# Kernel optimization log

Measured on AMD Instinct MI355X. Metric: run time of the kernel, lower is better.

The kernel has to match this reference:

```python
import math
import jax
import jax.numpy as jnp
from jax import lax
import numpy as np

D_MODEL = 1024
BATCH = 32
SEQ = 2048
DEPTH = 2

CTX_LEN = 256
GRID_W = 64

GLA_HEADS = 6
GLA_DK = 32
GLA_DV = 64
GLA_GATE_RANK = 16
GLA_TAU = 16.0
GLA_CHUNK = 64
NAT_HEADS = 4
NAT_DH = 64
NAT_WIN_R = 8
NAT_WIN_C = 16
RW_HEADS = 6
RW_DH = 64
RW_DECAY_RANK = 64
RW_A_RANK = 64
RW_GATE_RANK = 128
RW_GN_EPS = 64e-5
RW_DECAY_SCALE = math.exp(-0.5)

ROPE_BASE = 10000.0
LN_EPS = 1e-5

GLA_QK = GLA_HEADS * GLA_DK
GLA_V = GLA_HEADS * GLA_DV
NAT_W = NAT_HEADS * NAT_DH
RW_W = RW_HEADS * RW_DH
MIX_WIDTH = GLA_V + NAT_W + RW_W
FFN_HIDDEN = ((8 * D_MODEL + 3 * 256 - 1) // (3 * 256)) * 256

GLA_SIZES = (GLA_QK, GLA_QK, GLA_V, GLA_V, 2 * GLA_GATE_RANK)
NAT_SIZES = (NAT_W, NAT_W, NAT_W)
RW_SIZES = (RW_W, RW_W, RW_W, 2 * RW_DECAY_RANK, 2 * RW_A_RANK, RW_GATE_RANK)
GLA_COLS = 2 * GLA_QK + 2 * GLA_V + 2 * GLA_GATE_RANK
NAT_COLS = 3 * NAT_W
RW_COLS = 3 * RW_W + 2 * RW_DECAY_RANK + 2 * RW_A_RANK + RW_GATE_RANK
IN_COLS = GLA_COLS + NAT_COLS + RW_COLS


def split_cols(t, sizes):
    return jnp.split(t, [int(s) for s in np.cumsum(sizes)[:-1]], axis=-1)


def layer_norm(x, w, b):
    xf = x.astype(jnp.float32)
    mu = jnp.mean(xf, axis=-1, keepdims=True)
    var = jnp.mean(jnp.square(xf - mu), axis=-1, keepdims=True)
    return (xf - mu) * lax.rsqrt(var + LN_EPS) * w.astype(jnp.float32) + b.astype(jnp.float32)


def rms_norm(x, w):
    xf = x.astype(jnp.float32)
    return xf * lax.rsqrt(jnp.mean(jnp.square(xf), axis=-1, keepdims=True) + LN_EPS) * w.astype(jnp.float32)


def group_norm_heads(x, w, b):
    xf = x.astype(jnp.float32)
    mu = jnp.mean(xf, axis=-1, keepdims=True)
    var = jnp.mean(jnp.square(xf - mu), axis=-1, keepdims=True)
    y = (xf - mu) * lax.rsqrt(var + RW_GN_EPS)
    return y * w.reshape(RW_HEADS, RW_DH).astype(jnp.float32) + b.reshape(RW_HEADS, RW_DH).astype(jnp.float32)


def ada_modulation(cvec, w_mod, b_mod):
    m = jax.nn.silu(cvec) @ w_mod + b_mod
    return jnp.split(m, 6, axis=-1)


def axial_rope_tables(n_tok, dim):
    t = jnp.arange(n_tok, dtype=jnp.int32)
    row = (t // GRID_W).astype(jnp.float32)
    col = (t % GRID_W).astype(jnp.float32)
    n_freq = dim // 4
    inv = ROPE_BASE ** (-jnp.arange(n_freq, dtype=jnp.float32) / n_freq)
    ang = jnp.concatenate([row[:, None] * inv, col[:, None] * inv], axis=-1)
    return jnp.cos(ang), jnp.sin(ang)


def apply_rope(x, cos, sin):
    xf = x.astype(jnp.float32)
    x1, x2 = xf[..., 0::2], xf[..., 1::2]
    c, s = cos[:, None, :], sin[:, None, :]
    return jnp.stack([x1 * c - x2 * s, x1 * s + x2 * c], axis=-1).reshape(x.shape)


def gla_chunked(q, k, v, logd, s0, with_out=True):
    B, H, L, DK = q.shape
    DV = v.shape[-1]
    C = GLA_CHUNK
    N = L // C
    q, k, v = (t.astype(jnp.float32).reshape(B, H, N, C, t.shape[-1]) for t in (q, k, v))
    b = jnp.cumsum(logd.astype(jnp.float32).reshape(B, H, N, C, DK), axis=3)
    b_last = b[:, :, :, -1]
    chunk_kv = jnp.einsum('bhnck,bhncv->bhnkv', k * jnp.exp(b_last[:, :, :, None] - b), v)

    def step(S, inp):
        dec, kv = inp
        return dec[..., None] * S + kv, S

    s_final, s_start = lax.scan(step, s0, (jnp.moveaxis(jnp.exp(b_last), 2, 0), jnp.moveaxis(chunk_kv, 2, 0)))
    if not with_out:
        return None, s_final
    q_e = q * jnp.exp(b)
    k_e = k * jnp.exp(-b)
    lower = jnp.tril(jnp.ones((C, C), dtype=bool))
    att = jnp.where(lower, jnp.einsum('bhnik,bhnjk->bhnij', q_e, k_e), 0.0)
    o = (jnp.einsum('bhnij,bhnjv->bhniv', att, v)
         + jnp.einsum('bhnik,bhnkv->bhniv', q_e, jnp.moveaxis(s_start, 0, 2)))
    return o.reshape(B, H, L, DV), s_final


def gla_two_way(q, k, v, logd2, s0f, s0b, with_out=True):
    of, sf = gla_chunked(q, k, v, logd2[0], s0f, with_out)
    rev = lambda t: jnp.flip(t, axis=2)
    ob, sb = gla_chunked(rev(q), rev(k), rev(v), rev(logd2[1]), s0b, with_out)
    o = of + rev(ob) if with_out else None
    return o, sf, sb


def gla_group(parts_l, parts_c, gate_up, gate_b, norm_w, rope, ctx_out):
    def prep(parts, rope_tab):
        q, k, v, g, dn = parts
        B, L, _ = q.shape
        q = q.reshape(B, L, GLA_HEADS, GLA_DK)
        k = k.reshape(B, L, GLA_HEADS, GLA_DK)
        if rope_tab is not None:
            q = apply_rope(q, *rope_tab)
            k = apply_rope(k, *rope_tab)
        z = jnp.einsum('blgr,grk->gblk', dn.reshape(B, L, 2, GLA_GATE_RANK), gate_up) + gate_b[:, None, None, :]
        logd = jax.nn.log_sigmoid(z.astype(jnp.float32)) / GLA_TAU
        logd = logd.reshape(2, B, L, GLA_HEADS, GLA_DK).transpose(0, 1, 3, 2, 4)
        bhld = lambda t: jnp.swapaxes(t, 1, 2)
        return (bhld(q) * GLA_DK ** -0.5, bhld(k), bhld(v.reshape(B, L, GLA_HEADS, GLA_DV)), logd, g)

    def readout(o, g):
        o = jnp.swapaxes(o, 1, 2)
        B, L = o.shape[:2]
        gate = jax.nn.silu(g.reshape(B, L, GLA_HEADS, GLA_DV).astype(jnp.float32))
        return (rms_norm(o, norm_w) * gate).reshape(B, L, GLA_V)

    qc, kc, vc, dc, gc = prep(parts_c, None)
    s0 = jnp.zeros((qc.shape[0], GLA_HEADS, GLA_DK, GLA_DV), jnp.float32)
    oc, sf, sb = gla_two_way(qc, kc, vc, dc, s0, s0, ctx_out)
    ql, kl, vl, dl, gl = prep(parts_l, rope)
    ol, _, _ = gla_two_way(ql, kl, vl, dl, sf, sb)
    return readout(ol, gl), (readout(oc, gc) if ctx_out else None)


def nat_group(parts_l, parts_c, rpb, ctx_out):
    ql, kl, vl = (t.reshape(t.shape[0], t.shape[1], NAT_HEADS, NAT_DH) for t in parts_l)
    qc, kc, vc = (t.reshape(t.shape[0], t.shape[1], NAT_HEADS, NAT_DH) for t in parts_c)
    B, L = ql.shape[:2]
    R = L // GRID_W
    KR = min(NAT_WIN_R, R)
    KC = NAT_WIN_C
    scale = NAT_DH ** -0.5
    r_idx = jnp.arange(R)
    rows = jnp.clip(r_idx - KR // 2, 0, R - KR)[:, None] + jnp.arange(KR)[None, :]
    cq = jnp.arange(GRID_W)
    col0 = jnp.clip(cq - KC // 2, 0, GRID_W - KC)
    in_win = (cq[None, :] >= col0[:, None]) & (cq[None, :] < col0[:, None] + KC)
    dr = rows - r_idx[:, None] + NAT_WIN_R - 1
    dc = jnp.clip(cq[None, :] - cq[:, None], -(KC - 1), KC - 1) + KC - 1
    bias = rpb[:, dr][:, :, :, dc].transpose(0, 1, 3, 2, 4)

    qg = ql.reshape(B, R, GRID_W, NAT_HEADS, NAT_DH)
    kg = kl.reshape(B, R, GRID_W, NAT_HEADS, NAT_DH)[:, rows]
    vg = vl.reshape(B, R, GRID_W, NAT_HEADS, NAT_DH)[:, rows]
    s_loc = jnp.einsum('brqhd,brkwhd->bhrqkw', qg, kg).astype(jnp.float32) * scale + bias
    s_loc = jnp.where(in_win[:, None, :], s_loc, -jnp.inf)
    s_ctx = jnp.einsum('brqhd,bchd->bhrqc', qg, kc).astype(jnp.float32) * scale
    n_loc = KR * GRID_W
    s = jnp.concatenate([s_loc.reshape(B, NAT_HEADS, R, GRID_W, n_loc), s_ctx], axis=-1)
    p = jax.nn.softmax(s, axis=-1)
    p_loc = p[..., :n_loc].reshape(B, NAT_HEADS, R, GRID_W, KR, GRID_W)
    o = (jnp.einsum('bhrqkw,brkwhd->brqhd', p_loc, vg.astype(jnp.float32))
         + jnp.einsum('bhrqc,bchd->brqhd', p[..., n_loc:], vc.astype(jnp.float32)))
    out_l = o.reshape(B, L, NAT_W)
    if not ctx_out:
        return out_l, None
    sc = jnp.einsum('bihd,bjhd->bhij', qc, kc).astype(jnp.float32) * scale
    oc = jnp.einsum('bhij,bjhd->bihd', jax.nn.softmax(sc, axis=-1), vc.astype(jnp.float32))
    return out_l, oc.reshape(B, qc.shape[1], NAT_W)


def centred_shift(y, mu):
    pad = jnp.pad(y, ((0, 0), (1, 1), (0, 0)))
    return y + (0.5 * (pad[:, :-2] + pad[:, 2:]) - y) * mu


def rwkv7_scan(r, w, k, v, kk, a, s0):
    def step(S, inp):
        r_t, w_t, k_t, v_t, kk_t, a_t = inp
        sa = jnp.einsum('bhvk,bhk->bhv', S, -kk_t)
        S = (S * w_t[:, :, None, :] + sa[..., None] * (kk_t * a_t)[:, :, None, :]
             + v_t[..., None] * k_t[:, :, None, :])
        return S, jnp.einsum('bhvk,bhk->bhv', S, r_t)

    s_final, o = lax.scan(step, s0, tuple(jnp.moveaxis(t, 1, 0) for t in (r, w, k, v, kk, a)))
    return jnp.moveaxis(o, 0, 1), s_final


def rwkv_group(P_l, P_c, mu, w0, wd2, a0, wa2, wg2, k_k, k_a, r_k, gn_w, gn_b, ctx_out):
    def heads(t):
        return t.reshape(t.shape[:-1] + (RW_HEADS, RW_DH)).astype(jnp.float32)

    def prep(P):
        y = centred_shift(P, mu)
        r, k, v, dd, ad, gd = split_cols(y, RW_SIZES)
        B, L, _ = r.shape
        d = w0[:, None, None] + jnp.einsum('blgr,grc->gblc', jnp.tanh(dd.reshape(B, L, 2, RW_DECAY_RANK)), wd2)
        w = jnp.exp(-RW_DECAY_SCALE * jax.nn.sigmoid(d.astype(jnp.float32)))
        a = jax.nn.sigmoid((a0[:, None, None] + jnp.einsum('blgr,grc->gblc', ad.reshape(B, L, 2, RW_A_RANK), wa2)).astype(jnp.float32))
        g = jax.nn.sigmoid(gd) @ wg2
        kk = heads(k * k_k)
        kk = kk * lax.rsqrt(jnp.sum(kk * kk, axis=-1, keepdims=True) + 1e-12)
        kmod = k[None].astype(jnp.float32) * (1.0 + (a - 1.0) * k_a)
        return heads(r), heads(w), heads(kmod), heads(v), kk, heads(a), g

    def two_way(st, s0f, s0b):
        r, w, k, v, kk, a, _ = st
        of, sf = rwkv7_scan(r, w[0], k[0], v, kk, a[0], s0f)
        rev = lambda t: jnp.flip(t, axis=1)
        ob, sb = rwkv7_scan(rev(r), rev(w[1]), rev(k[1]), rev(v), rev(kk), rev(a[1]), s0b)
        return of + rev(ob), sf, sb

    def readout(o, st):
        r, _, k, v, _, _, g = st
        B, L = o.shape[:2]
# ... rest of the reference not shown
```

## Files before the change

### kernel.hip

```cpp
#include <hip/hip_runtime.h>
#include <hip/hip_cooperative_groups.h>
#include <cstdio>
#include <cstdint>
namespace cg = cooperative_groups;
namespace pg8 {
#define PG8_LAS __attribute__((address_space(3)))
typedef unsigned short bf16_t;
typedef short bf16x8 __attribute__((ext_vector_type(8)));
typedef float f32x4 __attribute__((ext_vector_type(4)));
typedef unsigned u32x4 __attribute__((ext_vector_type(4)));
constexpr int BM = 256, BK = 64, HALF = 128, HTB = HALF * BK * 2  , STAGE_BYTES = 8 * HTB, NXCD = 8, WGM = 8;

__host__ __device__ __forceinline__ int lds_byte(int r, int c) { const int st = (r >> 4) * 2 + (c >> 5), rr = r & 15, cc = c & 31, ob = rr * 64 + cc * 2; return st * 1024 + (ob ^ (((ob >> 9) & 1) << 5)); }
__host__ __device__ __forceinline__ void stage_rc(int b, int& R, int& C) { const int st = b / 1024, sb = b % 1024, swz = sb ^ (((sb >> 9) & 1) << 5); R = (st >> 1) * 16 + swz / 64; C = (st & 1) * 32 + (swz % 64) / 2; }
__host__ __device__ __forceinline__ int perm32(int rho) { const int n = rho >> 4, i = rho & 15; return 8 * (i >> 2) + 4 * n + (i & 3); }

struct Unit { int pm, pn; };
struct Gemm { const bf16_t* A; const bf16_t* Bt; int M, N, K; };

struct StaticOrder {
    int nM, nN, nwg, G, c;
    __host__ __device__ void init(int M, int N, int G_, int c_) { nM = M / BM; nN = N / BM; nwg = nM * nN; G = G_; c = c_; }
    __host__ __device__ bool next(int i, Unit& u) const {
        const long L = (long)i * G + c; if (L >= nwg) return false;
// ... 207 lines not shown
    PG8_WAIT_V(0);
    if constexpr (!ALIGN_EPI) { if (wr == 0) PG8_BAR; }
    PG8_BAR;
    if constexpr (Epi::AFTER_DRAIN) { E.fused(acc, cur, wr, wc, fr, fq, lds, wid, lane); S.done(cur); }
#undef PG8_SA
#undef PG8_SB
#undef PG8_STAGE
#undef PG8_LDA
#undef PG8_LDB
#undef PG8_MMA
#undef PG8_WAIT_V
#undef PG8_WAIT_L
#undef PG8_BAR
#undef PG8_SCHED
}
}

#define DI __device__ __forceinline__
#define LAS __attribute__((address_space(3)))
using pg8::bf16_t; using pg8::bf16x8; using pg8::f32x4; using pg8::u32x4; using pg8::cvtpk; using pg8::sigm;
typedef float f32x2 __attribute__((ext_vector_type(2)));
typedef unsigned u32x2 __attribute__((ext_vector_type(2)));

#ifndef NAT_GLA_PCT
#define NAT_GLA_PCT 0
#endif
#ifndef MIXMASK
#define MIXMASK 3
#endif
#ifndef ROLEMASK
#define ROLEMASK 15
#endif
#ifndef PHMASK
#define PHMASK 0xffff
#endif
constexpr int NTHR = 512, NWAVE = 8, LDS_BYTES = 147456;
constexpr int D = 1024, NB = 32, SL = 2048, CL = 256, ML = NB * SL, MC = NB * CL, MT = ML + MC;
constexpr int INC = 3488, PLD = 3584, FH = 2816, LOLD = 1920;
constexpr int C_GQ = 0, C_GK = 192, C_GV = 384, C_GG = 768, C_GDN = 1152;
constexpr int C_NQ = 1184, C_NK = 1440, C_NV = 1696;
constexpr int C_RW = 1952;
constexpr size_t OFF_WIN = 0, OFF_WOUT = 7340032, OFF_W13 = 9437184, OFF_W2 = 20971520, OFF_BT2 = 26738688, WLB = 28311552;
constexpr size_t WS_MOD = 2 * WLB, WS_ROPE = WS_MOD + 1622016, WS_BON = WS_ROPE + 262144, WS_VT = WS_BON + 3538944, WS_AY = WS_VT + 37748736,
                 WS_PB = WS_AY + 150994944, WS_LO = WS_PB + 528482304, WS_BAR = WS_LO + 283115520, WS_END = WS_BAR + 16384;

struct Params { const float* in[29]; float* out; unsigned char* ws; };
enum { I_X = 0, I_C, I_CTX, I_CCTX, I_WMOD, I_BMOD, I_WIN, I_GUP, I_GB, I_GNW, I_RPB, I_MU, I_W0, I_WD2, I_A0, I_WA2, I_WG2, I_KK, I_KA, I_RK, I_GNWT, I_GNB,
       I_WOUT, I_LN1W, I_LN1B, I_W13, I_W2, I_LN2W, I_LN2B };

DI const float* pin(const Params& p, int i) { asm volatile("" : "+s"(i)); return p.in[i]; }
DI float bf2f(bf16_t h) { return __uint_as_float(((unsigned)h) << 16); }
DI float bflo(unsigned u) { return __uint_as_float(u << 16); }
DI float bfhi(unsigned u) { return __uint_as_float(u & 0xffff0000u); }
DI bf16_t f2bf(float f) { return (bf16_t)(cvtpk(f, 0.f) & 0xffffu); }
DI float shx(float v, int m, int lane) { return __int_as_float(__builtin_amdgcn_ds_bpermute((lane ^ m) << 2, __float_as_int(v))); }
#define DPPF(v, ctrl) __int_as_float(__builtin_amdgcn_mov_dpp(__float_as_int(v), (ctrl), 0xf, 0xf, true))
DI float sum4(float v) { v += DPPF(v, 0xB1); v += DPPF(v, 0x4E); return v; }
DI float sum8(float v) { v = sum4(v); v += DPPF(v, 0x141); return v; }
DI float sum16(float v) { v = sum8(v); v += DPPF(v, 0x140); return v; }
DI float x16_sum(float x) { const auto r = __builtin_amdgcn_permlane16_swap(__float_as_uint(x), __float_as_uint(x), false, false); return __uint_as_float(r[0]) + __uint_as_float(r[1]); }
DI float x32_sum(float x) { const auto r = __builtin_amdgcn_permlane32_swap(__float_as_uint(x), __float_as_uint(x), false, false); return __uint_as_float(r[0]) + __uint_as_float(r[1]); }
DI float x16_max(float x) { const auto r = __builtin_amdgcn_permlane16_swap(__float_as_uint(x), __float_as_uint(x), false, false); return fmaxf(__uint_as_float(r[0]), __uint_as_float(r[1])); }
DI float x32_max(float x) { const auto r = __builtin_amdgcn_permlane32_swap(__float_as_uint(x), __float_as_uint(x), false, false); return fmaxf(__uint_as_float(r[0]), __uint_as_float(r[1])); }
// ... 48 lines not shown
            for (int kk = 0; kk < 128; ++kk) { const int k = wave * 128 + kk; const float w = wp[(size_t)k * 6144];
#pragma unroll
                for (int bi = 0; bi < 33; ++bi) acc[bi] += sc[k * 33 + bi] * w; }
            for (int w = 0; w < NWAVE; ++w) {
                if (wave == w) {
#pragma unroll
                    for (int bi = 0; bi < 33; ++bi) { if (w == 0) part[bi * 64 + lane] = acc[bi]; else part[bi * 64 + lane] += acc[bi]; } }
                __syncthreads();
            }
            for (int i = tid; i < 33 * 64; i += NTHR) { const int bi = i >> 6, n = i & 63; MOD[(size_t)(l * 33 + bi) * 6144 + n0 + n] = part[i] + pin(p, I_BMOD)[l * 6144 + n0 + n]; }
            __syncthreads();
        }
        __syncthreads();
    }
    const int gw = blockIdx.x * NWAVE + wave, NGW = gridDim.x * NWAVE;
    const int gt = blockIdx.x * NTHR + tid, NGT = gridDim.x * NTHR;
    {
        LAS float* scr = (LAS float*)(lds + wave * 8448);
        constexpr int IT_IN = 16 * 109, IT_OUT = 16 * 32, IT_13 = 16 * 176, IT_2 = 44 * 32, IT_L = IT_IN + IT_OUT + IT_13 + IT_2;
        for (int it = gw; it < 2 * IT_L; it += NGW) {
            const int l = it / IT_L; int r = it % IT_L;
            unsigned char* wl = ws + (size_t)l * WLB;
            if (r < IT_IN) { const int kb = r / 109, nb = r % 109;
                transpose_item(pin(p, I_WIN) + (size_t)l * 1024 * INC, INC, (bf16_t*)(wl + OFF_WIN), 1024, (size_t)nb * 32, kb * 64, nb * 32, scr, lane); continue; }
            r -= IT_IN;
            if (r < IT_OUT) { const int kb = r / 32, nb = r % 32;
                transpose_item(pin(p, I_WOUT) + (size_t)l * 1024 * 1024, 1024, (bf16_t*)(wl + OFF_WOUT), 1024, (size_t)nb * 32, kb * 64, nb * 32, scr, lane); continue; }
            r -= IT_OUT;
            if (r < IT_13) { const int kb = r / 176, nb = r % 176; const int n0 = nb * 32;
                const int j = n0 < FH ? n0 : n0 - FH; const size_t drow = (size_t)(256 * (j / 128) + (n0 < FH ? 0 : 128) + (j % 128));
                transpose_item(pin(p, I_W13) + (size_t)l * 1024 * 2 * FH, 2 * FH, (bf16_t*)(wl + OFF_W13), 1024, drow, kb * 64, n0, scr, lane); continue; }
            r -= IT_13;
            { const int kb = r / 32, nb = r % 32;
                transpose_item(pin(p, I_W2) + (size_t)l * FH * 1024, 1024, (bf16_t*)(wl + OFF_W2), FH, (size_t)nb * 32, kb * 64, nb * 32, scr, lane); }
        }
    }
    for (int i = gt; i < 2 * 96 * 1024; i += NGT) { const int l = i / (96 * 1024), r = i % (96 * 1024); ((bf16_t*)(ws + (size_t)l * WLB + OFF_WIN))[(size_t)INC * 1024 + r] = 0; }
    for (int i = gt; i < 2 * 2048 * 384; i += NGT) {
        const int l = i / (2048 * 384), r = i % (2048 * 384), n = r / 384, k = r % 384;
        float v = 0.f;
        if (n < 1536) { const int g = n / 768, h = (n % 768) / 128, which = (n % 128) / 64, ch = n % 64, c = h * 64 + ch;
            const int kb = which ? 128 + 64 * g : 64 * g;
            if (k >= kb && k < kb + 64) v = (which ? pin(p, I_WA2) : pin(p, I_WD2))[((size_t)(l * 2 + g) * 64 + (k - kb)) * 384 + c]; }
        else if (n < 1920) { if (k >= 256) v = pin(p, I_WG2)[((size_t)l * 128 + (k - 256)) * 384 + (n - 1536)]; }
        ((bf16_t*)(ws + (size_t)l * WLB + OFF_BT2))[r] = f2bf(v);
    }
    for (int i = gt; i < SL * 16; i += NGT) { const int t = i >> 4, pi = i & 15; const float pos = (float)(pi < 8 ? (t >> 6) : (t & 63));
        const float inv = powf(10000.0f, -(float)(pi & 7) * 0.125f); const float ang = pos * inv;
        float* rt = (float*)(ws + WS_ROPE) + (size_t)i * 2; rt[0] = cosf(ang); rt[1] = sinf(ang); }
}

DI void phase_modulate0(const Params& p, int lane, int wave) {
    const int gw = blockIdx.x * NWAVE + wave, NGW = gridDim.x * NWAVE;
    const float* MOD = (const float*)(p.ws + WS_MOD); bf16_t* A = (bf16_t*)(p.ws + WS_AY);
    for (int row = gw; row < MT; row += NGW) {
        const float* src = row < ML ? pin(p, I_X) + (size_t)row * D : pin(p, I_CTX) + (size_t)(row - ML) * D;
        const int bi = row < ML ? (row >> 11) : 32; const float* md = MOD + (size_t)bi * 6144;
#pragma unroll
        for (int j = 0; j < 4; ++j) { const int c = 4 * (lane + 64 * j); const f32x4 v = *(const f32x4*)(src + c), sh = *(const f32x4*)(md + c), sc = *(const f32x4*)(md + 1024 + c);
            u32x2 o; o.x = cvtpk(v[0] * (1.f + sc[0]) + sh[0], v[1] * (1.f + sc[1]) + sh[1]); o.y = cvtpk(v[2] * (1.f + sc[2]) + sh[2], v[3] * (1.f + sc[3]) + sh[3]);
            *(u32x2*)(A + (size_t)row * D + c) = o; }
    }
}
DI void phase_ln(const Params& p, int lane, int wave, int nrows, const float* lnw, const float* lnb, const float* modl, int sh_ofs, int sc_ofs, bool write_x, bool write_A) {
    const int gw = blockIdx.x * NWAVE + wave, NGW = gridDim.x * NWAVE;
    bf16_t* A = (bf16_t*)(p.ws + WS_AY); float* tc = (float*)(p.ws + WS_VT);
    f32x4 nx[4];
    if (gw < nrows) { const float* t0 = gw < ML ? p.out + (size_t)gw * D : tc + (size_t)(gw - ML) * D;
#pragma unroll
        for (int j = 0; j < 4; ++j) nx[j] = *(const f32x4*)(t0 + 4 * (lane + 64 * j)); }
    for (int row = gw; row < nrows; row += NGW) {
        const bool lat = row < ML;
        float* t = lat ? p.out + (size_t)row * D : tc + (size_t)(row - ML) * D;
        const int bi = lat ? (row >> 11) : 32;
        f32x4 v[4]; float s = 0.f;
#pragma unroll
        for (int j = 0; j < 4; ++j) { v[j] = nx[j]; s += (v[j][0] + v[j][1]) + (v[j][2] + v[j][3]); }
        { const int rn = row + NGW; if (rn < nrows) { const float* tn = rn < ML ? p.out + (size_t)rn * D : tc + (size_t)(rn - ML) * D;
#pragma unroll
            for (int j = 0; j < 4; ++j) nx[j] = *(const f32x4*)(tn + 4 * (lane + 64 * j)); } }
        const float mean = wave_sum(s, lane) * (1.f / D); float s2 = 0.f;
#pragma unroll
        for (int j = 0; j < 4; ++j) { v[j] = v[j] - mean; s2 += (v[j][0] * v[j][0] + v[j][1] * v[j][1]) + (v[j][2] * v[j][2] + v[j][3] * v[j][3]); }
        const float rstd = rsqrtf(wave_sum(s2, lane) * (1.f / D) + 1e-5f);
        const float* md = modl + (size_t)bi * 6144;
#pragma unroll
        for (int j = 0; j < 4; ++j) { const int c = 4 * (lane + 64 * j); const f32x4 w = *(const f32x4*)(lnw + c), b = *(const f32x4*)(lnb + c);
            f32x4 y; y[0] = v[j][0] * rstd * w[0] + b[0]; y[1] = v[j][1] * rstd * w[1] + b[1]; y[2] = v[j][2] * rstd * w[2] + b[2]; y[3] = v[j][3] * rstd * w[3] + b[3];
            if (write_x) *(f32x4*)(t + c) = y;
            if (write_A) { const f32x4 sh = *(const f32x4*)(md + sh_ofs + c), sc = *(const f32x4*)(md + sc_ofs + c);
                u32x2 o; o.x = cvtpk(y[0] * (1.f + sc[0]) + sh[0], y[1] * (1.f + sc[1]) + sh[1]); o.y = cvtpk(y[2] * (1.f + sc[2]) + sh[2], y[3] * (1.f + sc[3]) + sh[3]);
                *(u32x2*)(A + (size_t)row * D + c) = o; } }
    }
}

DI void phase_prep(const Params& p, int l, LAS unsigned char* lds, int lane, int wave) {
    const int gw = blockIdx.x * NWAVE + wave, NGW = gridDim.x * NWAVE;
    const bf16_t* PB = (const bf16_t*)(p.ws + WS_PB); bf16_t* A2 = (bf16_t*)(p.ws + WS_AY); bf16_t* VT = (bf16_t*)(p.ws + WS_VT);
    {
        const int j8 = lane < 48 ? 8 * lane : 0, kind = j8 >> 7;
        float mu[8];
        { const float* m = pin(p, I_MU) + (size_t)l * 1536 + 1152 + j8;
#pragma unroll
          for (int j = 0; j < 8; ++j) mu[j] = m[j]; }
        for (int row = gw; row < MT; row += NGW) {
            const bool lat = row < ML; const int t = lat ? (row & (SL - 1)) : ((row - ML) & (CL - 1)); const int Ls = lat ? SL : CL;
            const bf16_t* pr = PB + (size_t)row * PLD + C_RW + 1152 + j8;
            const u32x4 r0 = *(const u32x4*)pr, rm = *(const u32x4*)(t > 0 ? pr - PLD : pr), rp = *(const u32x4*)(t < Ls - 1 ? pr + PLD : pr);
            const float mm = t > 0 ? 0.5f : 0.f, mp = t < Ls - 1 ? 0.5f : 0.f;
            float c0[8], cm[8], cp[8], o[8];
            cvt8(r0, c0); cvt8(rm, cm); cvt8(rp, cp);
#pragma unroll
            for (int j = 0; j < 8; ++j) { const float y = c0[j] + ((mm * cm[j] + mp * cp[j]) - c0[j]) * mu[j];
// ... 268 lines not shown
        const LAS f32x4* Wn = (const LAS f32x4*)bn;
        const f32x2 vv2 = (f32x2){vv, vv};
        f32x2 oacc[4];
#pragma unroll
        for (int i = 0; i < 4; ++i) oacc[i] = (f32x2){0.f, 0.f};
#pragma unroll
        for (int gi = 0; gi < 2; ++gi) {
            const int cu = gi, nx = gi ^ 1;
#pragma unroll
            for (int j = 0; j < 4; ++j) { const LAS f32x4* Wx = gi == 0 ? W : Wn; const int i = gi == 0 ? 4 + j : j;
                U[nx][3 * j] = Wx[i]; U[nx][3 * j + 1] = Wx[8 + i]; U[nx][3 * j + 2] = Wx[16 + i]; }
            if (gi == 1) vv = bn[96 + lane];
#pragma unroll
            for (int j = 0; j < 4; ++j) { const int i = 4 * gi + j; const f32x4 a4 = U[cu][3 * j], k4 = U[cu][3 * j + 1], q4 = U[cu][3 * j + 2];
                S[2 * i] = S[2 * i] * (f32x2){a4[0], a4[1]} + vv2 * (f32x2){k4[0], k4[1]}; S[2 * i + 1] = S[2 * i + 1] * (f32x2){a4[2], a4[3]} + vv2 * (f32x2){k4[2], k4[3]};
                oacc[(2 * i) & 3] += S[2 * i] * (f32x2){q4[0], q4[1]}; oacc[(2 * i + 1) & 3] += S[2 * i + 1] * (f32x2){q4[2], q4[3]}; }
            asm volatile("" : "+v"(oacc[0]), "+v"(oacc[1]), "+v"(oacc[2]), "+v"(oacc[3]) :: "memory");
        }
        const f32x2 o2 = (oacc[0] + oacc[1]) + (oacc[2] + oacc[3]);
        int row, ts, Ls; step_row(16 * c + st, g, b, row, ts, Ls);
        { const float ov = o2[0] + o2[1]; if (!dry || ov == 1.2345e37f) AY[(size_t)row * D + g * 384 + h * 64 + lane] = f2bf(ov); }
    }
}
DI void scan_unit_rw(const Params& p, int l, int su, LAS unsigned char* lds, int tid, int lane, int wave, bool dry) {
    LAS float* RWB = (LAS float*)lds; LAS float* CSB = (LAS float*)(lds + 143616);
    __syncthreads();
    for (int i = tid; i < 2 * 384; i += NTHR) { const int sl = i / 384, r = i % 384, a = r >> 6, ch = r & 63; const int it = 2 * su + sl, hh = (it >> 1) % 6;
        float v;
        if (a < 3) v = pin(p, I_MU)[(size_t)l * 1536 + a * 384 + hh * 64 + ch];
        else v = (a == 3 ? pin(p, I_KK) : (a == 4 ? pin(p, I_KA) : pin(p, I_RK)))[(size_t)l * 384 + hh * 64 + ch];
        CSB[i] = v; }
    __syncthreads();
    if (wave < 4) {
        asm volatile("" : "+v"(lane));
        const int slot = wave >> 1, hf = wave & 1, item = 2 * su + slot;
        f32x2 S[16];
#pragma unroll
        for (int i = 0; i < 16; ++i) S[i] = (f32x2){0.f, 0.f};
        __syncthreads();
        for (int c = 0; c < NCHUNK; ++c) { rwkv_scan_chunk(p, item, c, RWB + (slot * 2 + (c & 1)) * RW_BUF, S, lane, hf, dry); __syncthreads(); }
    } else if (wave < 6) {
        asm volatile("" : "+v"(lane));
        const int slot = wave & 1, item = 2 * su + slot;
        RwRaw R; rwkv_load(p, item, 0, R, lane);
        rwkv_compute(p, item, 0, R, RWB + (slot * 2 + 0) * RW_BUF, CSB + slot * 384, lane);
        rwkv_load(p, item, 1, R, lane);
        __syncthreads();
        for (int c = 0; c < NCHUNK; ++c) {
            if (c + 1 < NCHUNK) { rwkv_compute(p, item, c + 1, R, RWB + (slot * 2 + ((c + 1) & 1)) * RW_BUF, CSB + slot * 384, lane); if (c + 2 < NCHUNK) rwkv_load(p, item, c + 2, R, lane); }
            __syncthreads(); }
    } else {
        __syncthreads();
        for (int c = 0; c < NCHUNK; ++c) __syncthreads();
    }
}
DI void scan_unit_gl(const Params& p, int l, int gu, LAS unsigned char* lds, int tid, int lane, int wave, bool dry) {
    LAS float* GLB = (LAS float*)lds; LAS float* GUB = (LAS float*)(lds + 122880);
    __syncthreads();
    for (int i = tid; i < 6 * 544; i += NTHR) { const int sl = i / 544, r = i % 544; const int it = 6 * gu + sl, gg = it & 1, hh = (it >> 1) % 6;
        GUB[i] = r < 512 ? pin(p, I_GUP)[((size_t)(l * 2 + gg) * 16 + (r >> 5)) * 192 + hh * 32 + (r & 31)] : pin(p, I_GB)[(size_t)(l * 2 + gg) * 192 + hh * 32 + (r - 512)]; }
    __syncthreads();
    if (wave < 6) {
        asm volatile("" : "+v"(lane));
        const int item = 6 * gu + wave;
        f32x2 Sg[16];
#pragma unroll
        for (int i = 0; i < 16; ++i) Sg[i] = (f32x2){0.f, 0.f};
        __syncthreads();
        for (int c = 0; c < NCHUNK; ++c) { gla_scan_chunk(p, item, c, GLB + (wave * 2 + (c & 1)) * GL_BUF, Sg, lane, dry); __syncthreads(); }
    } else {
        asm volatile("" : "+v"(lane));
        const int s0 = (wave - 6) * 3;
        GlRaw R0, R1, R2;
        gla_load(p, 6 * gu + s0, 0, R0, lane); gla_load(p, 6 * gu + s0 + 1, 0, R1, lane); gla_load(p, 6 * gu + s0 + 2, 0, R2, lane);
        gla_compute(p, 6 * gu + s0, 0, R0, GLB + ((s0) * 2) * GL_BUF, GUB + (s0) * 544, lane);
        gla_compute(p, 6 * gu + s0 + 1, 0, R1, GLB + ((s0 + 1) * 2) * GL_BUF, GUB + (s0 + 1) * 544, lane);
        gla_compute(p, 6 * gu + s0 + 2, 0, R2, GLB + ((s0 + 2) * 2) * GL_BUF, GUB + (s0 + 2) * 544, lane);
        gla_load(p, 6 * gu + s0, 1, R0, lane); gla_load(p, 6 * gu + s0 + 1, 1, R1, lane); gla_load(p, 6 * gu + s0 + 2, 1, R2, lane);
        __syncthreads();
        for (int c = 0; c < NCHUNK; ++c) {
            if (c + 1 < NCHUNK) { const int nb = (c + 1) & 1;
                gla_compute(p, 6 * gu + s0, c + 1, R0, GLB + ((s0) * 2 + nb) * GL_BUF, GUB + (s0) * 544, lane);
                gla_compute(p, 6 * gu + s0 + 1, c + 1, R1, GLB + ((s0 + 1) * 2 + nb) * GL_BUF, GUB + (s0 + 1) * 544, lane);
                gla_compute(p, 6 * gu + s0 + 2, c + 1, R2, GLB + ((s0 + 2) * 2 + nb) * GL_BUF, GUB + (s0 + 2) * 544, lane);
                if (c + 2 < NCHUNK) { gla_load(p, 6 * gu + s0, c + 2, R0, lane); gla_load(p, 6 * gu + s0 + 1, c + 2, R1, lane); gla_load(p, 6 * gu + s0 + 2, c + 2, R2, lane); } }
            __syncthreads(); }
    }
}
DI void phase_mixers(const Params& p, int l, LAS unsigned char* lds, int tid, int lane, int wave, bool dry = false, int which = 3) {
    const int G = gridDim.x, bx = blockIdx.x;
    if (which & 1) for (int u = bx; u < 256; u += G) { if (u < 192) scan_unit_rw(p, l, u, lds, tid, lane, wave, dry); else scan_unit_gl(p, l, u - 192, lds, tid, lane, wave, dry); }
    const int nnat = NB * 4 * 32 * 4, nnatc = l == 0 ? NB * 4 * 16 : 0;
    if (which & 2) {
        const int ntot = nnat + nnatc;
        int n1 = 0;
        if (G == 256 && NAT_GLA_PCT > 0) {
            n1 = (ntot * NAT_GLA_PCT / 100) & ~7;
            if (bx >= 192) for (int id = (bx - 192) * NWAVE + wave; id < n1; id += 64 * NWAVE) { if (id < nnat) nat_unit(p, l, id, false, lane); else nat_unit(p, l, id - nnat, true, lane); }
        }
        int nwv = G * NWAVE, w0v = bx * NWAVE + wave;
        if (G == 256 && NAT_GLA_PCT < 0) { nwv = 192 * NWAVE; if (bx >= 192) w0v = ntot; }
        for (int id = n1 + w0v; id < ntot; id += nwv) { if (id < nnat) nat_unit(p, l, id, false, lane); else nat_unit(p, l, id - nnat, true, lane); }
    }
}

DI void phase_readout(const Params& p, int l, int nrows, int lane, int wave) {
    const int gw = blockIdx.x * NWAVE + wave, NGW = gridDim.x * NWAVE;
    const bf16_t* PB = (const bf16_t*)(p.ws + WS_PB); bf16_t* AY = (bf16_t*)(p.ws + WS_AY);
    const float* LOf = (const float*)(p.ws + WS_LO); const bf16_t* LOb = (const bf16_t*)(p.ws + WS_LO); const float* BON = (const float*)(p.ws + WS_BON);
    const bool act = lane < 48; const int c8 = act ? 8 * lane : 0, h = c8 >> 6;
    float nw[8], gnw[8], gnb[8], mu[8];
    { const float* a = pin(p, I_GNW) + l * 64 + (c8 & 63); const float* b = pin(p, I_GNWT) + l * 384 + c8; const float* c = pin(p, I_GNB) + l * 384 + c8; const float* d = pin(p, I_MU) + (size_t)l * 1536 + 768 + c8;
#pragma unroll
      for (int j = 0; j < 8; ++j) { nw[j] = a[j]; gnw[j] = b[j]; gnb[j] = c[j]; mu[j] = d[j]; } }
    for (int row = gw; row < nrows; row += NGW) {
        const bool lat = row < ML; const int t = lat ? (row & (SL - 1)) : ((row - ML) & (CL - 1)); const int Ls = lat ? SL : CL;
        const bf16_t* pr = PB + (size_t)row * PLD; bf16_t* yr = AY + (size_t)row * D;
        const u32x4 r_of = *(const u32x4*)(yr + c8), r_ob = *(const u32x4*)(yr + 384 + c8), r_gg = *(const u32x4*)(pr + C_GG + c8);
        const u32x4 r_nat = *(const u32x4*)(yr + 768 + 8 * (lane & 31));
        const float* lf = LOf + (size_t)row * (LOLD / 2) + c8;
        const f32x4 f0 = *(const f32x4*)lf, f1 = *(const f32x4*)(lf + 4), b0 = *(const f32x4*)(lf + 384), b1 = *(const f32x4*)(lf + 388);
        const bf16_t* pv = pr + C_RW + 768 + c8;
        const u32x4 r_v0 = *(const u32x4*)pv, r_vm = *(const u32x4*)(t > 0 ? pv - PLD : pv), r_vp = *(const u32x4*)(t < Ls - 1 ? pv + PLD : pv);
        const u32x4 r_gt = *(const u32x4*)(LOb + (size_t)row * LOLD + 1536 + c8);
        const float bon = BON[(size_t)row * 12 + h] + BON[(size_t)row * 12 + 6 + h];
        const float mm = t > 0 ? 0.5f : 0.f, mp = t < Ls - 1 ? 0.5f : 0.f;
        float of[8], ob[8], gg[8], v0[8], vm[8], vp[8], gt[8];
        cvt8(r_of, of); cvt8(r_ob, ob); cvt8(r_gg, gg); cvt8(r_v0, v0); cvt8(r_vm, vm); cvt8(r_vp, vp); cvt8(r_gt, gt);
        float og[8], orw[8]; float ss = 0.f, sm = 0.f;
#pragma unroll
        for (int j = 0; j < 8; ++j) { og[j] = of[j] + ob[j]; ss += og[j] * og[j]; orw[j] = (j < 4 ? f0[j & 3] : f1[j & 3]) + (j < 4 ? b0[j & 3] : b1[j & 3]); sm += orw[j]; }
        ss = sum8(ss); sm = sum8(sm);
        const float mean = sm * (1.f / 64.f); float sq = 0.f;
#pragma unroll
        for (int j = 0; j < 8; ++j) { orw[j] -= mean; sq += orw[j] * orw[j]; }
        sq = sum8(sq);
        float e1 = 1e-5f, e2 = 64e-5f; asm volatile("" : "+v"(e1), "+v"(e2));
        const float rg = rsqrtf(ss * (1.f / 64.f) + e1), rn = rsqrtf(sq * (1.f / 64.f) + e2);
        float yg[8], yw[8];
#pragma unroll
        for (int j = 0; j < 8; ++j) { yg[j] = og[j] * rg * nw[j] * (gg[j] * sigm(gg[j]));
            const float vs = v0[j] + ((mm * vm[j] + mp * vp[j]) - v0[j]) * mu[j];
            yw[j] = (orw[j] * rn * gnw[j] + gnb[j] + bon * vs) * gt[j]; }
        asm volatile("s_waitcnt vmcnt(0)" ::: "memory");
        if (act) { u32x4 o; o.x = cvtpk(yg[0], yg[1]); o.y = cvtpk(yg[2], yg[3]); o.z = cvtpk(yg[4], yg[5]); o.w = cvtpk(yg[6], yg[7]); *(u32x4*)(yr + c8) = o;
            u32x4 w; w.x = cvtpk(yw[0], yw[1]); w.y = cvtpk(yw[2], yw[3]); w.z = cvtpk(yw[4], yw[5]); w.w = cvtpk(yw[6], yw[7]); *(u32x4*)(yr + 640 + c8) = w; }
        if (lane < 32) *(u32x4*)(yr + 384 + 8 * lane) = r_nat;
    }
}

#define XB_TMO      128
#define XB_XCNT(j)  (256  + 64 * (j))
#define XB_XSUB(j)  (1280 + 64 * (j))
#define XB_XGEN(j)  (2304 + 64 * (j))
#define XB_TOP      3328
#define XB_TOPGEN   3392
#define XCD_BAR_WORDS 3456
#define XB_SPIN_CAP (1u << 18)

__device__ __forceinline__ unsigned xb_ld(unsigned* p)              { return __hip_atomic_load(p, __ATOMIC_RELAXED, __HIP_MEMORY_SCOPE_AGENT); }
__device__ __forceinline__ unsigned xb_add(unsigned* p, unsigned v) { return __hip_atomic_fetch_add(p, v, __ATOMIC_RELAXED, __HIP_MEMORY_SCOPE_AGENT); }
__device__ __forceinline__ unsigned xb_xcc_id() { return (unsigned)__builtin_amdgcn_s_getreg((3 << 11) | 20) & 0xFu; }
#define XB_SPIN(cond, bar) do { unsigned _sp = 0; while (cond) { __builtin_amdgcn_s_sleep(1); \
    if ((++_sp & 255u) == 0u) { if (xb_ld(&(bar)[XB_TMO])) break; if (_sp > XB_SPIN_CAP) { atomicAdd(&(bar)[XB_TMO], 1u); break; } } } } while (0)

struct XcdBarrier {
    unsigned* bar; unsigned x;
    volatile LAS unsigned* st;
};

// ... 27 lines not shown
        const unsigned old = xb_add(&bar[XB_XSUB(b.x)], 1u);
        const unsigned gen = old / nloc;
        if (old + 1u == (gen + 1u) * nloc) {
            __builtin_amdgcn_fence(__ATOMIC_RELEASE, "agent");
            asm volatile("s_waitcnt vmcnt(0)" ::: "memory");
            const unsigned og = xb_add(&bar[XB_TOP], 1u);
            const unsigned tg = og / nx;
            if (og + 1u == (tg + 1u) * nx) xb_add(&bar[XB_TOPGEN], 1u);
            else XB_SPIN(xb_ld(&bar[XB_TOPGEN]) == tg, bar);
            __builtin_amdgcn_fence(__ATOMIC_ACQUIRE, "agent");
            xb_add(&bar[XB_XGEN(b.x)], 1u);
            asm volatile("s_waitcnt vmcnt(0)" ::: "memory");
        } else {
            XB_SPIN(xb_ld(&bar[XB_XGEN(b.x)]) == gen, bar);
            __builtin_amdgcn_fence(__ATOMIC_ACQUIRE, "agent");
            asm volatile("s_waitcnt vmcnt(0)" ::: "memory");
        }
    }
    __syncthreads();
}


DI void grid_sync_probe() { cg::this_grid().sync(); }
DI void run_step(const Params& p, const int step, LAS unsigned char* lds, int tid, int lane, int wave) {
    const int G = gridDim.x, bx = blockIdx.x;
    unsigned char* ws = p.ws;
    const float* MOD = (const float*)(ws + WS_MOD);
    float* TC = (float*)(ws + WS_VT);
    {
        const int l = step < 2 ? 0 : (step - 2) / 10, st = step < 2 ? -1 : (step - 2) % 10;
        unsigned char* wl = ws + (size_t)l * WLB;
        const float* modl = MOD + (size_t)l * 33 * 6144;
        const int Mff = l == 0 ? MT : ML;
        if (st == 0 || st == 2 || st == 5 || st == 7 || st == 8) {
            const bf16_t* gA = (const bf16_t*)(ws + WS_AY); const bf16_t* gB; int gM = Mff, gN = 1024, gK = 1024, mode = 2;
            bf16_t* eO = (bf16_t*)(ws + WS_PB); const float* ex = (const float*)p.out; const float* exc = (const float*)TC; int gofs = 2 * 1024;
            if (st == 0) { gB = (const bf16_t*)(wl + OFF_WIN); gM = MT; gN = PLD; mode = 0; }
            else if (st == 2) { gB = (const bf16_t*)(wl + OFF_BT2); gM = MT; gN = 2048; gK = 384; mode = 1; eO = (bf16_t*)(ws + WS_LO); }
            else if (st == 5) { gB = (const bf16_t*)(wl + OFF_WOUT); if (l == 0) { ex = pin(p, I_X); exc = pin(p, I_CTX); } }
            else if (st == 7) { gB = (const bf16_t*)(wl + OFF_W13); gN = 2 * FH; mode = 3; }
            else { gA = (const bf16_t*)(ws + WS_PB); gB = (const bf16_t*)(wl + OFF_W2); gK = FH; gofs = 5 * 1024; }
            asm volatile("" : "+s"(gK), "+s"(gM), "+s"(gN), "+s"(mode), "+s"(gofs));
            asm volatile("" : "+s"(gA), "+s"(gB), "+s"(eO), "+s"(ex), "+s"(exc));
            const pg8::Gemm g{gA, gB, gM, gN, gK};
            const pg8::EpiAny E{mode, pg8::EpiStoreBf16{eO, PLD}, pg8::EpiLora{eO, pin(p, I_W0) + (size_t)l * 768, pin(p, I_A0) + (size_t)l * 768},
                                pg8::EpiRes{ex, exc, p.out, TC, modl, gofs}, pg8::EpiSwiglu{eO}};
            pg8::StaticOrder S; S.init(g.M, g.N, G, bx);
#if defined(PROBE_GEMM)
            int nrep = (st == 0 || st == 2 || st == 7) ? 2 : 1; asm volatile("" : "+s"(nrep));
#pragma unroll 1
            for (int rep = 0; rep < nrep; ++rep) { pg8::gemm_phase<pg8::EpiAny, pg8::StaticOrder, true, true>(lds, g, S, E, tid); __syncthreads(); }
#else
            pg8::gemm_phase<pg8::EpiAny, pg8::StaticOrder, true, true>(lds, g, S, E, tid);
#endif
        }
#ifndef ONLYGEMM
        else if (step == 0) phase_prologue(p, lds, tid, lane, wave);
        else if (step == 1) phase_modulate0(p, lane, wave);
        else if (st == 1) phase_prep(p, l, lds, lane, wave);
#if defined(PROBE_MIX)
        else if (st == 3) { int nrep = 2; asm volatile("" : "+s"(nrep));
#pragma unroll 1
            for (int rep = 0; rep < nrep; ++rep) { phase_mixers(p, l, lds, tid, lane, wave, rep + 1 < nrep, rep + 1 < nrep ? PROBE_MIX : 3); __syncthreads(); grid_sync_probe(); } }
#else
        else if (st == 3) phase_mixers(p, l, lds, tid, lane, wave);
#endif
        else if (st == 4) phase_readout(p, l, Mff, lane, wave);
        else if (st == 6) phase_ln(p, lane, wave, Mff, pin(p, I_LN1W) + l * 1024, pin(p, I_LN1B) + l * 1024, modl, 3 * 1024, 4 * 1024, true, true);
        else {
            if (l == 0) phase_ln(p, lane, wave, MT, pin(p, I_LN2W), pin(p, I_LN2B), MOD + (size_t)33 * 6144, 0, 1024, true, true);
            else phase_ln(p, lane, wave, ML, pin(p, I_LN2W) + 1024, pin(p, I_LN2B) + 1024, modl, 0, 1024, true, false);
        }
#endif
    }
}
#ifdef MULTI_LAUNCH
template <int STEP> __global__ void __launch_bounds__(NTHR, 2) k_step(Params p) {
    extern __shared__ __attribute__((aligned(16))) unsigned char smem[];
    const int tid = threadIdx.x, lane = tid & 63, wave = __builtin_amdgcn_readfirstlane(tid >> 6);
    run_step(p, STEP, (LAS unsigned char*)smem, tid, lane, wave);
}
template <int STEP> static void launch_steps(const Params& p, int grid, hipStream_t stream) {
    static bool attr_done = false;
    if (!attr_done) { (void)hipFuncSetAttribute((const void*)k_step<STEP>, hipFuncAttributeMaxDynamicSharedMemorySize, LDS_BYTES); attr_done = true; }
    hipLaunchKernelGGL(k_step<STEP>, dim3(grid), dim3(NTHR), LDS_BYTES, stream, p);
    if constexpr (STEP + 1 < 22) launch_steps<STEP + 1>(p, grid, stream);
}
#else
__global__ void __launch_bounds__(NTHR, 2) hybrid_fwd(Params p) {
    extern __shared__ __attribute__((aligned(16))) unsigned char smem[];
    LAS unsigned char* lds = (LAS unsigned char*)smem;
    cg::grid_group grid = cg::this_grid();
    const int wave0 = __builtin_amdgcn_readfirstlane((int)threadIdx.x >> 6);
    volatile LAS unsigned* MISC = (volatile LAS unsigned*)(lds + LDS_BYTES - 64);
#if defined(PROBE_REPEAT)
    bool repeated = false;
#endif
#pragma unroll 1
    for (int step = 0; step < 22; ++step) {
        unsigned msk = ~0u; int wave_ = wave0;
        asm volatile("" : "+s"(msk), "+s"(wave_));
        const int lane_ = (int)__builtin_amdgcn_mbcnt_hi(msk, __builtin_amdgcn_mbcnt_lo(msk, 0u));
        const int tid_ = wave_ * 64 + lane_;
        const int stepu = __builtin_amdgcn_readfirstlane(step);
        run_step(p, stepu, lds, tid_, lane_, wave_);
        XcdBarrier bar; bar.bar = (unsigned*)(p.ws + WS_BAR); bar.x = xb_xcc_id(); bar.st = MISC;
        if (stepu == 0) {
            if (tid_ < 2) MISC[tid_] = 0u;
            if (tid_ == 0) (void)xb_add(&bar.bar[XB_XCNT(bar.x)], 1u);
            grid.sync();
        } else if (stepu != 21) xcd_barrier(bar, tid_);
#if defined(PROBE_REPEAT)
        { const int st_ = step < 2 ? -1 : (step - 2) % 10; const bool rep_ok = ((PROBE_REPEAT & 1) && (st_ == 0 || st_ == 2 || st_ == 7)) || ((PROBE_REPEAT & 2) && st_ == 1) || ((PROBE_REPEAT & 4) && step == 0) || ((PROBE_REPEAT & 8) && step == 1);
          if (rep_ok && !repeated) { repeated = true; --step; } else repeated = false; }
#endif
    }
}
#endif

extern "C" void kernel_launch(void* const* d_in, const int* in_sizes, int n_in, void* d_out, int out_size, void* d_ws, size_t ws_size, hipStream_t stream) {
    static int grid = 0;
    if (grid == 0) {
        int dev = 0, cus = 0, per_cu = 0;
        if (n_in != 29 || ws_size < WS_END) { fprintf(stderr, "kernel_launch: unexpected n_in %d / ws_size %zu (need %zu)\n", n_in, ws_size, (size_t)WS_END); }
        hipGetDevice(&dev);
        hipDeviceGetAttribute(&cus, hipDeviceAttributeMultiprocessorCount, dev);
#ifndef MULTI_LAUNCH
        if (hipFuncSetAttribute((const void*)hybrid_fwd, hipFuncAttributeMaxDynamicSharedMemorySize, LDS_BYTES) != hipSuccess) fprintf(stderr, "kernel_launch: hipFuncSetAttribute failed\n");
        if (hipOccupancyMaxActiveBlocksPerMultiprocessor(&per_cu, (const void*)hybrid_fwd, NTHR, LDS_BYTES) != hipSuccess || per_cu < 1) { fprintf(stderr, "kernel_launch: occupancy query gave %d\n", per_cu); per_cu = 1; }
#endif
        (void)hipGetLastError();
        grid = cus > 0 ? cus : 256;
    }
    Params p{};
// ... 12 lines not shown
```

Before: 9.268 ms.

## Overlap NAT attention with RWKV scan via idle waves and LDS flag handshakes

Swaps the per-chunk __syncthreads between the RWKV scan waves and the producer waves for LDS flag counters, so producers and consumers can run ahead of each other in a double-buffered pipeline. The two waves that used to sit idle during the RWKV scan now run a share of the neighbourhood-attention units, and the remaining NAT work is spread over the whole grid afterwards. The input-projection weight columns are reordered so the NAT block comes first (GLA columns shift after it), which changes the GEMM output layout. Dry-run store guards are added to the LN and readout phases for probing. Spin-waits on LDS flags add a risk of stalls or hangs if the ordering is wrong.

```diff
diff --git a/kernel.hip b/kernel.hip
--- a/kernel.hip
+++ b/kernel.hip
@@ -253,8 +253,8 @@
 typedef float f32x2 __attribute__((ext_vector_type(2)));
 typedef unsigned u32x2 __attribute__((ext_vector_type(2)));
 
-#ifndef NAT_GLA_PCT
-#define NAT_GLA_PCT 0
+#ifndef NAT_IN
+#define NAT_IN 24
 #endif
 #ifndef MIXMASK
 #define MIXMASK 3
@@ -268,8 +268,8 @@
 constexpr int NTHR = 512, NWAVE = 8, LDS_BYTES = 147456;
 constexpr int D = 1024, NB = 32, SL = 2048, CL = 256, ML = NB * SL, MC = NB * CL, MT = ML + MC;
 constexpr int INC = 3488, PLD = 3584, FH = 2816, LOLD = 1920;
-constexpr int C_GQ = 0, C_GK = 192, C_GV = 384, C_GG = 768, C_GDN = 1152;
-constexpr int C_NQ = 1184, C_NK = 1440, C_NV = 1696;
+constexpr int C_NQ = 0, C_NK = 256, C_NV = 512;
+constexpr int C_GQ = 768, C_GK = 960, C_GV = 1152, C_GG = 1536, C_GDN = 1920;
 constexpr int C_RW = 1952;
 constexpr size_t OFF_WIN = 0, OFF_WOUT = 7340032, OFF_W13 = 9437184, OFF_W2 = 20971520, OFF_BT2 = 26738688, WLB = 28311552;
 constexpr size_t WS_MOD = 2 * WLB, WS_ROPE = WS_MOD + 1622016, WS_BON = WS_ROPE + 262144, WS_VT = WS_BON + 3538944, WS_AY = WS_VT + 37748736,
@@ -364,7 +364,8 @@
             const int l = it / IT_L; int r = it % IT_L;
             unsigned char* wl = ws + (size_t)l * WLB;
             if (r < IT_IN) { const int kb = r / 109, nb = r % 109;
-                transpose_item(pin(p, I_WIN) + (size_t)l * 1024 * INC, INC, (bf16_t*)(wl + OFF_WIN), 1024, (size_t)nb * 32, kb * 64, nb * 32, scr, lane); continue; }
+                const int n0 = nb * 32; const int drow = n0 < 1184 ? n0 + 768 : (n0 < 1952 ? n0 - 1184 : n0);
+                transpose_item(pin(p, I_WIN) + (size_t)l * 1024 * INC, INC, (bf16_t*)(wl + OFF_WIN), 1024, (size_t)drow, kb * 64, n0, scr, lane); continue; }
             r -= IT_IN;
             if (r < IT_OUT) { const int kb = r / 32, nb = r % 32;
                 transpose_item(pin(p, I_WOUT) + (size_t)l * 1024 * 1024, 1024, (bf16_t*)(wl + OFF_WOUT), 1024, (size_t)nb * 32, kb * 64, nb * 32, scr, lane); continue; }
@@ -404,7 +405,7 @@
             *(u32x2*)(A + (size_t)row * D + c) = o; }
     }
 }
-DI void phase_ln(const Params& p, int lane, int wave, int nrows, const float* lnw, const float* lnb, const float* modl, int sh_ofs, int sc_ofs, bool write_x, bool write_A) {
+DI void phase_ln(const Params& p, int lane, int wave, int nrows, const float* lnw, const float* lnb, const float* modl, int sh_ofs, int sc_ofs, bool write_x, bool write_A, bool dry = false) {
     const int gw = blockIdx.x * NWAVE + wave, NGW = gridDim.x * NWAVE;
     bf16_t* A = (bf16_t*)(p.ws + WS_AY); float* tc = (float*)(p.ws + WS_VT);
     f32x4 nx[4];
@@ -429,8 +430,9 @@
 #pragma unroll
         for (int j = 0; j < 4; ++j) { const int c = 4 * (lane + 64 * j); const f32x4 w = *(const f32x4*)(lnw + c), b = *(const f32x4*)(lnb + c);
             f32x4 y; y[0] = v[j][0] * rstd * w[0] + b[0]; y[1] = v[j][1] * rstd * w[1] + b[1]; y[2] = v[j][2] * rstd * w[2] + b[2]; y[3] = v[j][3] * rstd * w[3] + b[3];
-            if (write_x) *(f32x4*)(t + c) = y;
-            if (write_A) { const f32x4 sh = *(const f32x4*)(md + sh_ofs + c), sc = *(const f32x4*)(md + sc_ofs + c);
+            const bool okst = !dry || y[0] == 1.2345e37f;
+            if (write_x && okst) *(f32x4*)(t + c) = y;
+            if (write_A && okst) { const f32x4 sh = *(const f32x4*)(md + sh_ofs + c), sc = *(const f32x4*)(md + sc_ofs + c);
                 u32x2 o; o.x = cvtpk(y[0] * (1.f + sc[0]) + sh[0], y[1] * (1.f + sc[1]) + sh[1]); o.y = cvtpk(y[2] * (1.f + sc[2]) + sh[2], y[3] * (1.f + sc[3]) + sh[3]);
                 *(u32x2*)(A + (size_t)row * D + c) = o; } }
     }
@@ -745,14 +747,17 @@
         { const float ov = o2[0] + o2[1]; if (!dry || ov == 1.2345e37f) AY[(size_t)row * D + g * 384 + h * 64 + lane] = f2bf(ov); }
     }
 }
-DI void scan_unit_rw(const Params& p, int l, int su, LAS unsigned char* lds, int tid, int lane, int wave, bool dry) {
+DI void lds_wait_ge(volatile LAS unsigned* f, unsigned v) { while (*f < v) __builtin_amdgcn_s_sleep(1); }
+DI void scan_unit_rw(const Params& p, int l, int su, LAS unsigned char* lds, int tid, int lane, int wave, bool dry, int nat_lo, int nat_hi, int nat_stride, int nnat) {
     LAS float* RWB = (LAS float*)lds; LAS float* CSB = (LAS float*)(lds + 143616);
+    volatile LAS unsigned* FLG = (volatile LAS unsigned*)(lds + 146688);
     __syncthreads();
     for (int i = tid; i < 2 * 384; i += NTHR) { const int sl = i / 384, r = i % 384, a = r >> 6, ch = r & 63; const int it = 2 * su + sl, hh = (it >> 1) % 6;
         float v;
         if (a < 3) v = pin(p, I_MU)[(size_t)l * 1536 + a * 384 + hh * 64 + ch];
         else v = (a == 3 ? pin(p, I_KK) : (a == 4 ? pin(p, I_KA) : pin(p, I_RK)))[(size_t)l * 384 + hh * 64 + ch];
         CSB[i] = v; }
+    if (tid < 8) FLG[tid] = 0u;
     __syncthreads();
     if (wave < 4) {
         asm volatile("" : "+v"(lane));
@@ -760,21 +765,28 @@
         f32x2 S[16];
 #pragma unroll
         for (int i = 0; i < 16; ++i) S[i] = (f32x2){0.f, 0.f};
-        __syncthreads();
-        for (int c = 0; c < NCHUNK; ++c) { rwkv_scan_chunk(p, item, c, RWB + (slot * 2 + (c & 1)) * RW_BUF, S, lane, hf, dry); __syncthreads(); }
+        for (int c = 0; c < NCHUNK; ++c) {
+            lds_wait_ge(FLG + slot, (unsigned)(c + 1));
+            asm volatile("" ::: "memory");
+            rwkv_scan_chunk(p, item, c, RWB + (slot * 2 + (c & 1)) * RW_BUF, S, lane, hf, dry);
+            asm volatile("s_waitcnt lgkmcnt(0)" ::: "memory");
+            FLG[2 + slot * 2 + hf] = (unsigned)(c + 1);
+        }
     } else if (wave < 6) {
         asm volatile("" : "+v"(lane));
         const int slot = wave & 1, item = 2 * su + slot;
         RwRaw R; rwkv_load(p, item, 0, R, lane);
-        rwkv_compute(p, item, 0, R, RWB + (slot * 2 + 0) * RW_BUF, CSB + slot * 384, lane);
-        rwkv_load(p, item, 1, R, lane);
-        __syncthreads();
         for (int c = 0; c < NCHUNK; ++c) {
-            if (c + 1 < NCHUNK) { rwkv_compute(p, item, c + 1, R, RWB + (slot * 2 + ((c + 1) & 1)) * RW_BUF, CSB + slot * 384, lane); if (c + 2 < NCHUNK) rwkv_load(p, item, c + 2, R, lane); }
-            __syncthreads(); }
+            if (c >= 2) { lds_wait_ge(FLG + 2 + slot * 2, (unsigned)(c - 1)); lds_wait_ge(FLG + 3 + slot * 2, (unsigned)(c - 1)); }
+            asm volatile("" ::: "memory");
+            rwkv_compute(p, item, c, R, RWB + (slot * 2 + (c & 1)) * RW_BUF, CSB + slot * 384, lane);
+            if (c + 1 < NCHUNK) rwkv_load(p, item, c + 1, R, lane);
+            asm volatile("s_waitcnt lgkmcnt(0)" ::: "memory");
+            FLG[slot] = (unsigned)(c + 1);
+        }
     } else {
-        __syncthreads();
-        for (int c = 0; c < NCHUNK; ++c) __syncthreads();
+        asm volatile("" : "+v"(lane));
+        for (int id = nat_lo + su * 2 + (wave - 6); id < nat_hi; id += nat_stride) { if (id < nnat) nat_unit(p, l, id, false, lane); else nat_unit(p, l, id - nnat, true, lane); }
     }
 }
 DI void scan_unit_gl(const Params& p, int l, int gu, LAS unsigned char* lds, int tid, int lane, int wave, bool dry) {
@@ -812,22 +824,13 @@
 }
 DI void phase_mixers(const Params& p, int l, LAS unsigned char* lds, int tid, int lane, int wave, bool dry = false, int which = 3) {
     const int G = gridDim.x, bx = blockIdx.x;
-    if (which & 1) for (int u = bx; u < 256; u += G) { if (u < 192) scan_unit_rw(p, l, u, lds, tid, lane, wave, dry); else scan_unit_gl(p, l, u - 192, lds, tid, lane, wave, dry); }
-    const int nnat = NB * 4 * 32 * 4, nnatc = l == 0 ? NB * 4 * 16 : 0;
-    if (which & 2) {
-        const int ntot = nnat + nnatc;
-        int n1 = 0;
-        if (G == 256 && NAT_GLA_PCT > 0) {
-            n1 = (ntot * NAT_GLA_PCT / 100) & ~7;
-            if (bx >= 192) for (int id = (bx - 192) * NWAVE + wave; id < n1; id += 64 * NWAVE) { if (id < nnat) nat_unit(p, l, id, false, lane); else nat_unit(p, l, id - nnat, true, lane); }
-        }
-        int nwv = G * NWAVE, w0v = bx * NWAVE + wave;
-        if (G == 256 && NAT_GLA_PCT < 0) { nwv = 192 * NWAVE; if (bx >= 192) w0v = ntot; }
-        for (int id = n1 + w0v; id < ntot; id += nwv) { if (id < nnat) nat_unit(p, l, id, false, lane); else nat_unit(p, l, id - nnat, true, lane); }
-    }
-}
-
-DI void phase_readout(const Params& p, int l, int nrows, int lane, int wave) {
+    const int nnat = NB * 4 * 32 * 4, nnatc = l == 0 ? NB * 4 * 16 : 0, ntot = nnat + nnatc;
+    const int n_in = (G == 256 && (which & 2)) ? min(ntot, 384 * NAT_IN) : 0;
+    if (which & 1) for (int u = bx; u < 256; u += G) { if (u < 192) scan_unit_rw(p, l, u, lds, tid, lane, wave, dry, 0, n_in, 384, nnat); else scan_unit_gl(p, l, u - 192, lds, tid, lane, wave, dry); }
+    if (which & 2) for (int id = n_in + bx * NWAVE + wave; id < ntot; id += G * NWAVE) { if (id < nnat) nat_unit(p, l, id, false, lane); else nat_unit(p, l, id - nnat, true, lane); }
+}
+
+DI void phase_readout(const Params& p, int l, int nrows, int lane, int wave, bool dry = false) {
     const int gw = blockIdx.x * NWAVE + wave, NGW = gridDim.x * NWAVE;
     const bf16_t* PB = (const bf16_t*)(p.ws + WS_PB); bf16_t* AY = (bf16_t*)(p.ws + WS_AY);
     const float* LOf = (const float*)(p.ws + WS_LO); const bf16_t* LOb = (const bf16_t*)(p.ws + WS_LO); const float* BON = (const float*)(p.ws + WS_BON);
@@ -866,9 +869,10 @@
             const float vs = v0[j] + ((mm * vm[j] + mp * vp[j]) - v0[j]) * mu[j];
             yw[j] = (orw[j] * rn * gnw[j] + gnb[j] + bon * vs) * gt[j]; }
         asm volatile("s_waitcnt vmcnt(0)" ::: "memory");
-        if (act) { u32x4 o; o.x = cvtpk(yg[0], yg[1]); o.y = cvtpk(yg[2], yg[3]); o.z = cvtpk(yg[4], yg[5]); o.w = cvtpk(yg[6], yg[7]); *(u32x4*)(yr + c8) = o;
+        const bool okst = !dry || yg[0] == 1.2345e37f;
+        if (act && okst) { u32x4 o; o.x = cvtpk(yg[0], yg[1]); o.y = cvtpk(yg[2], yg[3]); o.z = cvtpk(yg[4], yg[5]); o.w = cvtpk(yg[6], yg[7]); *(u32x4*)(yr + c8) = o;
             u32x4 w; w.x = cvtpk(yw[0], yw[1]); w.y = cvtpk(yw[2], yw[3]); w.z = cvtpk(yw[4], yw[5]); w.w = cvtpk(yw[6], yw[7]); *(u32x4*)(yr + 640 + c8) = w; }
-        if (lane < 32) *(u32x4*)(yr + 384 + 8 * lane) = r_nat;
+        if (lane < 32 && okst) *(u32x4*)(yr + 384 + 8 * lane) = r_nat;
     }
 }
 
@@ -942,7 +946,7 @@
 
 
 DI void grid_sync_probe() { cg::this_grid().sync(); }
-DI void run_step(const Params& p, const int step, LAS unsigned char* lds, int tid, int lane, int wave) {
+DI void run_step(const Params& p, const int step, LAS unsigned char* lds, int tid, int lane, int wave, bool dry = false) {
     const int G = gridDim.x, bx = blockIdx.x;
     unsigned char* ws = p.ws;
     const float* MOD = (const float*)(ws + WS_MOD);
@@ -985,11 +989,11 @@
 #else
         else if (st == 3) phase_mixers(p, l, lds, tid, lane, wave);
 #endif
-        else if (st == 4) phase_readout(p, l, Mff, lane, wave);
-        else if (st == 6) phase_ln(p, lane, wave, Mff, pin(p, I_LN1W) + l * 1024, pin(p, I_LN1B) + l * 1024, modl, 3 * 1024, 4 * 1024, true, true);
+        else if (st == 4) phase_readout(p, l, Mff, lane, wave, dry);
+        else if (st == 6) phase_ln(p, lane, wave, Mff, pin(p, I_LN1W) + l * 1024, pin(p, I_LN1B) + l * 1024, modl, 3 * 1024, 4 * 1024, true, true, dry);
         else {
-            if (l == 0) phase_ln(p, lane, wave, MT, pin(p, I_LN2W), pin(p, I_LN2B), MOD + (size_t)33 * 6144, 0, 1024, true, true);
-            else phase_ln(p, lane, wave, ML, pin(p, I_LN2W) + 1024, pin(p, I_LN2B) + 1024, modl, 0, 1024, true, false);
+            if (l == 0) phase_ln(p, lane, wave, MT, pin(p, I_LN2W), pin(p, I_LN2B), MOD + (size_t)33 * 6144, 0, 1024, true, true, dry);
+            else phase_ln(p, lane, wave, ML, pin(p, I_LN2W) + 1024, pin(p, I_LN2B) + 1024, modl, 0, 1024, true, false, dry);
         }
 #endif
     }
@@ -1013,7 +1017,7 @@
     cg::grid_group grid = cg::this_grid();
     const int wave0 = __builtin_amdgcn_readfirstlane((int)threadIdx.x >> 6);
     volatile LAS unsigned* MISC = (volatile LAS unsigned*)(lds + LDS_BYTES - 64);
-#if defined(PROBE_REPEAT)
+#if defined(PROBE_REPEAT) || defined(PROBE_DRY)
     bool repeated = false;
 #endif
 #pragma unroll 1
@@ -1023,13 +1027,21 @@
         const int lane_ = (int)__builtin_amdgcn_mbcnt_hi(msk, __builtin_amdgcn_mbcnt_lo(msk, 0u));
         const int tid_ = wave_ * 64 + lane_;
         const int stepu = __builtin_amdgcn_readfirstlane(step);
+#if defined(PROBE_DRY)
+        const int sd_ = stepu < 2 ? -1 : (stepu - 2) % 10; const bool wantdry = ((PROBE_DRY & 1) && (sd_ == 6 || sd_ == 9)) || ((PROBE_DRY & 2) && sd_ == 4);
+        run_step(p, stepu, lds, tid_, lane_, wave_, wantdry && !repeated);
+#else
         run_step(p, stepu, lds, tid_, lane_, wave_);
+#endif
         XcdBarrier bar; bar.bar = (unsigned*)(p.ws + WS_BAR); bar.x = xb_xcc_id(); bar.st = MISC;
         if (stepu == 0) {
             if (tid_ < 2) MISC[tid_] = 0u;
             if (tid_ == 0) (void)xb_add(&bar.bar[XB_XCNT(bar.x)], 1u);
             grid.sync();
         } else if (stepu != 21) xcd_barrier(bar, tid_);
+#if defined(PROBE_DRY)
+        if (wantdry && !repeated) { repeated = true; --step; } else repeated = false;
+#endif
 #if defined(PROBE_REPEAT)
         { const int st_ = step < 2 ? -1 : (step - 2) % 10; const bool rep_ok = ((PROBE_REPEAT & 1) && (st_ == 0 || st_ == 2 || st_ == 7)) || ((PROBE_REPEAT & 2) && st_ == 1) || ((PROBE_REPEAT & 4) && step == 0) || ((PROBE_REPEAT & 8) && step == 1);
           if (rep_ok && !repeated) { repeated = true; --step; } else repeated = false; }
```

After: 8.903 ms. 1.04x faster.
